# Kernel optimization log

Measured on AMD Instinct MI355X. Metric: run time of the kernel, lower is better.

Reference implementation:

```python
import math
import jax, jax.numpy as jnp
from jax import lax
import numpy as np

D_MODEL = 1024
BATCH = 32
SEQ = 256
DEPTH = 2
DEC_BATCH = 8
DEC_SEQ = 4096

GRID_W = 64
POS_BASE = 10000.0
N_DIR = 2
N_HEADS = 4
HEAD_DK = D_MODEL // (2 * N_HEADS)
HEAD_DV = D_MODEL // N_HEADS
DK = N_HEADS * HEAD_DK
DV = N_HEADS * HEAD_DV
GATE_RANK = 16
GATE_TAU = 16.0
CHUNK = 64
S5_WIDTH = D_MODEL // 2
S5_GROUP = 16
S5_GROUPS = S5_WIDTH // S5_GROUP
S5_STATE = 64
D_FF = 4 * D_MODEL
N_MOD = 6
EPS = 1e-6
SPLITS = (DK, DK, DV, DV, N_DIR * GATE_RANK, S5_WIDTH, D_MODEL, D_MODEL)
SPLIT_IDX = tuple(int(i) for i in np.cumsum(SPLITS)[:-1])
D_IN = int(sum(SPLITS))


def rms_norm(x, g):
    x32 = x.astype(jnp.float32)
    y = x32 * lax.rsqrt(jnp.mean(jnp.square(x32), -1, keepdims=True) + EPS) * g.astype(jnp.float32)
    return y.astype(x.dtype)


def grid_pos_embed(n_tokens, dim):
    rows = n_tokens // GRID_W
    r = jnp.repeat(jnp.arange(rows, dtype=jnp.float32), GRID_W)
    col = jnp.tile(jnp.arange(GRID_W, dtype=jnp.float32), rows)
    quarter = dim // 4
    omega = 1.0 / (POS_BASE ** (jnp.arange(quarter, dtype=jnp.float32) / quarter))
    ar = r[:, None] * omega
    ac = col[:, None] * omega
    return jnp.concatenate([jnp.sin(ar), jnp.cos(ar), jnp.sin(ac), jnp.cos(ac)], axis=-1)


def gla_scan(q, k, v, log_a, s0):
    B, T, H, _ = q.shape
    dv = v.shape[-1]
    n = T // CHUNK

    def blocks(a):
        return a.reshape(B, n, CHUNK, H, a.shape[-1]).transpose(1, 0, 3, 2, 4)

    qb, kb, vb, gb = blocks(q), blocks(k), blocks(v), blocks(log_a)
    cum = jnp.cumsum(gb, axis=3)
    total = cum[:, :, :, -1:, :]
    q_dec = qb * jnp.exp(cum)
    k_in = kb * jnp.exp(-cum)
    k_out = kb * jnp.exp(total - cum)
    mask = jnp.tril(jnp.ones((CHUNK, CHUNK), dtype=bool))
    scores = jnp.where(mask, jnp.einsum('nbhid,nbhjd->nbhij', q_dec, k_in), 0.0)
    o_intra = jnp.einsum('nbhij,nbhjv->nbhiv', scores, vb)

    def step(s, inp):
        qd, ko, vv, tot = inp
        o = jnp.einsum('bhid,bhdv->bhiv', qd, s)
        s = jnp.exp(tot[:, :, 0, :])[..., None] * s + jnp.einsum('bhjd,bhjv->bhdv', ko, vv)
        return s, o

    s_final, o_inter = lax.scan(step, s0, (q_dec, k_out, vb, total))
    o = (o_intra + o_inter).transpose(1, 0, 3, 2, 4).reshape(B, T, H, dv)
    return o, s_final


def gla_mixer(q, k, v, r, glr, w_gate_up, b_gate, norm_g, s0):
    B, T, _ = q.shape
    dtype = q.dtype
    f32 = jnp.float32
    qh = q.astype(f32).reshape(B, T, N_HEADS, HEAD_DK) * (HEAD_DK ** -0.5)
    kh = k.astype(f32).reshape(B, T, N_HEADS, HEAD_DK)
    vh = v.astype(f32).reshape(B, T, N_HEADS, HEAD_DV)
    z = jnp.einsum('btnr,nrk->btnk', glr.astype(f32).reshape(B, T, N_DIR, GATE_RANK),
                   w_gate_up.astype(f32)) + b_gate.astype(f32)
    log_a = (jax.nn.log_sigmoid(z) / GATE_TAU).reshape(B, T, N_DIR, N_HEADS, HEAD_DK)
    s0 = s0.astype(f32)
    o_f, s_f = gla_scan(qh, kh, vh, log_a[:, :, 0], s0[:, 0])
    flip = lambda a: jnp.flip(a, axis=1)
    o_b, s_b = gla_scan(flip(qh), flip(kh), flip(vh), flip(log_a[:, :, 1]), s0[:, 1])
    o = o_f + flip(o_b)
    o = o * lax.rsqrt(jnp.mean(jnp.square(o), -1, keepdims=True) + EPS) * norm_g.astype(f32)
    o = o.reshape(B, T, DV) * jax.nn.silu(r.astype(f32))
    return o.astype(dtype), jnp.stack([s_f, s_b], axis=1)


def _linear_recurrence(earlier, later):
    a_e, b_e = earlier
    a_l, b_l = later
    return a_l * a_e, a_l * b_e + b_l


def s5_direction(u, lam_re, lam_im, log_step, b_re, b_im, c_re, c_im, s0_re, s0_im):
    T = u.shape[1]
    lam = lax.complex(lam_re, lam_im)
    lam_bar = jnp.exp(lam * jnp.exp(log_step)[:, None])
    b_bar = ((lam_bar - 1.0) / lam)[..., None] * lax.complex(b_re, b_im)
    bu = jnp.einsum('btgn,gpn->tbgp', u.astype(jnp.complex64), b_bar)
    bu = bu.at[0].add(lam_bar * lax.complex(s0_re, s0_im))
    a = jnp.broadcast_to(lam_bar, (T, 1) + lam_bar.shape)
    _, s = lax.associative_scan(_linear_recurrence, (a, bu), axis=0)
    y = jnp.einsum('tbgp,gnp->btgn', s, lax.complex(c_re, c_im)).real
    return y, s[-1].real, s[-1].imag


def s5_mixer(u, s5_params, d, w_glu, b_glu, s0_re, s0_im):
    B, T, _ = u.shape
    f32 = jnp.float32
    u32 = u.astype(f32)
    ug = u32.reshape(B, T, S5_GROUPS, S5_GROUP)
    prm = [p_.astype(f32) for p_ in s5_params]
    s0_re = s0_re.astype(f32)
    s0_im = s0_im.astype(f32)
    y_f, f_re, f_im = s5_direction(ug, *[p_[0] for p_ in prm], s0_re[:, 0], s0_im[:, 0])
    y_b, b_re, b_im = s5_direction(jnp.flip(ug, 1), *[p_[1] for p_ in prm], s0_re[:, 1], s0_im[:, 1])
    y = (y_f + jnp.flip(y_b, 1)).reshape(B, T, S5_WIDTH) + d.astype(f32) * u32
    y = jax.nn.gelu(y)
    y = y * jax.nn.sigmoid(y @ w_glu.astype(f32) + b_glu.astype(f32))
    return y.astype(u.dtype), jnp.stack([f_re, b_re], axis=1), jnp.stack([f_im, b_im], axis=1)


def trunk_layer(x, mod, gla_s0, s5_s0_re, s5_s0_im, p):
    shift1, scale1, gate1, shift2, scale2, gate2 = jnp.split(mod[:, None, :], N_MOD, axis=-1)
    h = rms_norm(x, p["norm1_g"]) * (1 + scale1) + shift1
    q, k, v, r, glr, u, ga, gb = jnp.split(h @ p["w_in"], SPLIT_IDX, axis=-1)
    o_gla, gla_state = gla_mixer(q, k, v, r, glr, p["w_gate_up"], p["b_gate"], p["gla_norm_g"], gla_s0)
    o_s5, s5_re, s5_im = s5_mixer(u, p["s5"], p["s5_d"], p["w_glu"], p["b_glu"], s5_s0_re, s5_s0_im)
    merged = (jax.nn.sigmoid(ga) * (o_gla @ p["w_proj_gla"])
              + jax.nn.sigmoid(gb) * (o_s5 @ p["w_proj_s5"]))
    x = x + gate1 * (merged @ p["w_out"])
    h2 = rms_norm(x, p["norm2_g"]) * (1 + scale2) + shift2
    x = x + gate2 * (jnp.square(jax.nn.relu(h2 @ p["w_ff1"])) @ p["w_ff2"])
    return x, gla_state, s5_re, s5_im


def setup_inputs(seed: int = 0) -> dict:
    key = jax.random.key(seed)
    ks = iter(jax.random.split(key, 40))
    f32 = jnp.float32

    def nrm(shape, scale):
        return scale * jax.random.normal(next(ks), shape, f32)

    n_idx = jnp.arange(S5_STATE, dtype=f32)
    s5_shape = (DEPTH, N_DIR, S5_GROUPS, S5_STATE)
    return {
        "x_prompt": nrm((BATCH, SEQ, D_MODEL), 1.0),
        "x_sample": nrm((DEC_BATCH, DEC_SEQ, D_MODEL), 1.0),
        "c": nrm((DEC_BATCH, D_MODEL), 1.0),
        "cache_gla_state": nrm((DEC_BATCH, DEPTH, N_DIR, N_HEADS, HEAD_DK, HEAD_DV), 1.0),
        "state_s5_re": nrm((DEC_BATCH, DEPTH, N_DIR, S5_GROUPS, S5_STATE), 0.5),
        "state_s5_im": nrm((DEC_BATCH, DEPTH, N_DIR, S5_GROUPS, S5_STATE), 0.5),
        "c_ctx": nrm((D_MODEL,), 1.0),
        "w_mod": nrm((DEPTH, D_MODEL, N_MOD * D_MODEL), 0.5 * D_MODEL ** -0.5),
        "b_mod": nrm((DEPTH, N_MOD * D_MODEL), 0.02),
        "norm1_g": 1.0 + nrm((DEPTH, D_MODEL), 0.02),
        "w_in": nrm((DEPTH, D_MODEL, D_IN), D_MODEL ** -0.5),
        "w_gate_up": nrm((DEPTH, N_DIR, GATE_RANK, DK), GATE_RANK ** -0.5),
        "b_gate": nrm((DEPTH, N_DIR, DK), 0.1),
        "gla_norm_g": 1.0 + nrm((DEPTH, HEAD_DV), 0.02),
        "w_proj_gla": nrm((DEPTH, DV, D_MODEL), DV ** -0.5),
        "s5_lam_re": -0.5 + nrm(s5_shape, 0.01),
        "s5_lam_im": math.pi * n_idx + nrm(s5_shape, 0.01),
        "s5_log_step": jax.random.uniform(next(ks), (DEPTH, N_DIR, S5_GROUPS), f32,
                                          math.log(1e-3), math.log(1e-1)),
        "s5_b_re": nrm((DEPTH, N_DIR, S5_GROUPS, S5_STATE, S5_GROUP), (2 * S5_GROUP) ** -0.5),
        "s5_b_im": nrm((DEPTH, N_DIR, S5_GROUPS, S5_STATE, S5_GROUP), (2 * S5_GROUP) ** -0.5),
        "s5_c_re": nrm((DEPTH, N_DIR, S5_GROUPS, S5_GROUP, S5_STATE), S5_STATE ** -0.5),
        "s5_c_im": nrm((DEPTH, N_DIR, S5_GROUPS, S5_GROUP, S5_STATE), S5_STATE ** -0.5),
        "s5_d": nrm((DEPTH, S5_WIDTH), 0.5),
        "w_glu": nrm((DEPTH, S5_WIDTH, S5_WIDTH), S5_WIDTH ** -0.5),
        "b_glu": nrm((DEPTH, S5_WIDTH), 0.02),
        "w_proj_s5": nrm((DEPTH, S5_WIDTH, D_MODEL), S5_WIDTH ** -0.5),
        "w_out": nrm((DEPTH, D_MODEL, D_MODEL), D_MODEL ** -0.5),
        "norm2_g": 1.0 + nrm((DEPTH, D_MODEL), 0.02),
        "w_ff1": nrm((DEPTH, D_MODEL, D_FF), D_MODEL ** -0.5),
        "w_ff2": nrm((DEPTH, D_FF, D_MODEL), D_FF ** -0.5),
        "final_g": 1.0 + nrm((D_MODEL,), 0.02),
    }


def reference(x_prompt, x_sample, c, cache_gla_state, state_s5_re, state_s5_im, c_ctx,
              w_mod, b_mod, norm1_g, w_in, w_gate_up, b_gate, gla_norm_g, w_proj_gla,
              s5_lam_re, s5_lam_im, s5_log_step, s5_b_re, s5_b_im, s5_c_re, s5_c_im, s5_d,
              w_glu, b_glu, w_proj_s5, w_out, norm2_g, w_ff1, w_ff2, final_g):
    layers = [dict(norm1_g=norm1_g[l], w_in=w_in[l], w_gate_up=w_gate_up[l], b_gate=b_gate[l],
                   gla_norm_g=gla_norm_g[l], w_proj_gla=w_proj_gla[l],
                   s5=(s5_lam_re[l], s5_lam_im[l], s5_log_step[l], s5_b_re[l], s5_b_im[l],
                       s5_c_re[l], s5_c_im[l]),
                   s5_d=s5_d[l], w_glu=w_glu[l], b_glu=b_glu[l], w_proj_s5=w_proj_s5[l],
                   w_out=w_out[l], norm2_g=norm2_g[l], w_ff1=w_ff1[l], w_ff2=w_ff2[l])
              for l in range(DEPTH)]

    nb = x_prompt.shape[0]
    gla0 = jnp.zeros((nb, N_DIR, N_HEADS, HEAD_DK, HEAD_DV), jnp.float32)
    s50 = jnp.zeros((nb, N_DIR, S5_GROUPS, S5_STATE), jnp.float32)
    xc = x_prompt
    gla_list, s5_re_list, s5_im_list = [], [], []
    for l in range(DEPTH):
        mod_ctx = (jax.nn.silu(c_ctx) @ w_mod[l] + b_mod[l])[None]
        xc, g_st, s_re, s_im = trunk_layer(xc, mod_ctx, gla0, s50, s50, layers[l])
        gla_list.append(g_st)
        s5_re_list.append(s_re)
        s5_im_list.append(s_im)
    y_prompt = rms_norm(xc, final_g)
    new_gla_state = jnp.stack(gla_list, axis=1)
    new_s5_re = jnp.stack(s5_re_list, axis=1)
    new_s5_im = jnp.stack(s5_im_list, axis=1)

    xs = x_sample + grid_pos_embed(x_sample.shape[1], D_MODEL).astype(x_sample.dtype)
    for l in range(DEPTH):
        mod = jax.nn.silu(c) @ w_mod[l] + b_mod[l]
        xs, _, _, _ = trunk_layer(xs, mod, cache_gla_state[:, l], state_s5_re[:, l],
                                  state_s5_im[:, l], layers[l])
    y_sample = rms_norm(xs, final_g)

    return (y_prompt, y_sample, new_gla_state, new_s5_re, new_s5_im)
```

## Files before the change

kernel.hip:

```cpp
#include <hip/hip_runtime.h>
#include <hip/hip_cooperative_groups.h>
#include <cstdio>
namespace cg = cooperative_groups;

#ifndef MULTI_LAUNCH
#define MULTI_LAUNCH 0
#endif

#ifndef REP_MASK
#define REP_MASK 0
#endif
#ifndef PHASE_SEL
#define PHASE_SEL -1
#endif
#define EN(q) (PHASE_SEL < 0 || PHASE_SEL == (q))
#define LAS __attribute__((address_space(3)))
typedef unsigned short bf16_t;
typedef short bf16x8 __attribute__((ext_vector_type(8)));
typedef float f32x4 __attribute__((ext_vector_type(4)));
typedef unsigned u32x4 __attribute__((ext_vector_type(4)));
typedef unsigned u32x2 __attribute__((ext_vector_type(2)));

constexpr int NTHR = 512;
constexpr int TOK = 40960, TOKP = 8192;
// ... 108 lines not shown
        for (int b = 0; b < 2; ++b)
#pragma unroll
            for (int m = 0; m < 4; ++m)
#pragma unroll
                for (int n = 0; n < 2; ++n) acc[a][b][m][n] = (f32x4){0.f, 0.f, 0.f, 0.f};
    bf16x8 At[4][2], B0[2][2], B1[2][2];
    const char* cA = (const char*)g.A + ((size_t)cur.z * g.sA + (size_t)(cur.pm * BM + (cur.hf == 2 ? HALF : 0)) * g.lda) * 2;
    const char* cB = (const char*)g.Bt + ((size_t)cur.z * g.sB + (size_t)cur.pn * BM * K) * 2;
    PG8_STAGE(PG8_SB(0, 0), cB, voffB); PG8_STAGE(PG8_SB(0, 1), cB + hstepB, voffB); PG8_STAGE(PG8_SA(0, 0), cA, voffA); PG8_STAGE(PG8_SA(0, 1), cA + hstepA, voffA);
    if (wr == 1) PG8_BAR;
    PG8_WAIT_V(2); PG8_BAR;
    PG8_STAGE(PG8_SB(1, 0), cB + kstep, voffB); PG8_STAGE(PG8_SA(1, 0), cA + kstep, voffA); PG8_STAGE(PG8_SB(1, 1), cB + hstepB + kstep, voffB);
    PG8_WAIT_V(6); PG8_BAR;
    for (;;) {
        const bool has_next = S.next(ui + 1, nxt);
        const char* nA = has_next ? (const char*)g.A + ((size_t)nxt.z * g.sA + (size_t)(nxt.pm * BM + (nxt.hf == 2 ? HALF : 0)) * g.lda) * 2 : cA;
        const bool fullu = (cur.hf == 0);
        const char* nB = has_next ? (const char*)g.Bt + ((size_t)nxt.z * g.sB + (size_t)nxt.pn * BM * K) * 2 : cB;
        for (int t = 0; t < nt; t += 2) {
            const bool last = (t == nt - 2);
            const char* a1 = cA + (size_t)(t + 1) * kstep;
            const char* a2 = last ? nA : cA + (size_t)(t + 2) * kstep; const char* b2 = last ? nB : cB + (size_t)(t + 2) * kstep;
            const char* a3 = a2 + kstep; const char* b3 = b2 + kstep;
            PG8_LDB(B0, 0, 0); PG8_LDB(B1, 0, 1); PG8_SCHED; PG8_LDA(At, 0, 0); PG8_STAGE(PG8_SA(1, 1), a1 + hstepA, voffA);
            PG8_WAIT_V(8); PG8_WAIT_L(0); PG8_BAR; PG8_MMA(0, 0, At, B0); PG8_MMA(0, 1, At, B1); PG8_BAR; PG8_SCHED;
            if (fullu) PG8_LDA(At, 0, 1); PG8_STAGE(PG8_SB(0, 0), b2, voffB); PG8_STAGE(PG8_SB(0, 1), b2 + hstepB, voffB); PG8_STAGE(PG8_SA(0, 0), a2, voffA);
            PG8_WAIT_V(8); PG8_WAIT_L(0); PG8_BAR; if (fullu) { PG8_MMA(1, 0, At, B0); PG8_MMA(1, 1, At, B1); } PG8_BAR; PG8_SCHED;
            PG8_LDB(B0, 1, 0); PG8_LDB(B1, 1, 1); PG8_SCHED; PG8_LDA(At, 1, 0); PG8_STAGE(PG8_SA(0, 1), a2 + hstepA, voffA);
            PG8_WAIT_V(8); PG8_WAIT_L(0); PG8_BAR; PG8_MMA(0, 0, At, B0); PG8_MMA(0, 1, At, B1); PG8_BAR; PG8_SCHED;
            if (fullu) PG8_LDA(At, 1, 1); PG8_STAGE(PG8_SB(1, 0), b3, voffB); PG8_STAGE(PG8_SB(1, 1), b3 + hstepB, voffB); PG8_STAGE(PG8_SA(1, 0), a3, voffA);
            PG8_WAIT_V(8); PG8_WAIT_L(0); PG8_BAR; if (fullu) { PG8_MMA(1, 0, At, B0); PG8_MMA(1, 1, At, B1); } PG8_BAR; PG8_SCHED;
        }
        if (wr == 0) PG8_BAR;
        if (fullu) E.template tile<2>(acc, cur.z, cur.pm * BM + wr * 64 + fr, cur.pn * BM + wc * 32 + 4 * fq);
        else E.template tile<1>(acc, cur.z, cur.pm * BM + (cur.hf == 2 ? HALF : 0) + wr * 64 + fr, cur.pn * BM + wc * 32 + 4 * fq);
        if (!has_next) break;
#pragma unroll
        for (int a = 0; a < 2; ++a)
#pragma unroll
            for (int b = 0; b < 2; ++b)
#pragma unroll
                for (int m = 0; m < 4; ++m)
#pragma unroll
                    for (int n = 0; n < 2; ++n) acc[a][b][m][n] = (f32x4){0.f, 0.f, 0.f, 0.f};
        cur = nxt; cA = nA; cB = nB; ++ui;
        if (wr == 1) PG8_BAR;
    }
    PG8_WAIT_V(0);
    PG8_BAR;
#undef PG8_SA
#undef PG8_SB
#undef PG8_STAGE
#undef PG8_LDA
#undef PG8_LDB
#undef PG8_MMA
#undef PG8_WAIT_V
#undef PG8_WAIT_L
#undef PG8_BAR
#undef PG8_SCHED
}
}

#define EPI_SIMPLE_TILE() \
    template <int NAI> __device__ __forceinline__ void tile(const f32x4 (&acc)[2][2][4][2], int z, int row0, int col0) const { \
        _Pragma("unroll") for (int ai = 0; ai < NAI; ++ai) _Pragma("unroll") for (int m = 0; m < 4; ++m) _Pragma("unroll") for (int bj = 0; bj < 2; ++bj) _Pragma("unroll") for (int n = 0; n < 2; ++n) \
            (*this)(z, row0 + ai * 128 + m * 16, col0 + bj * 128 + n * 16, acc[ai][bj][m][n]); }
#define EPI_PIPE_TILE() \
    template <int NAI> __device__ __forceinline__ void tile(const f32x4 (&acc)[2][2][4][2], int z, int row0, int col0) const { \
        Pre pre; begin(row0, col0, pre); L buf[2][8]; \
        _Pragma("unroll") for (int mm = 0; mm < 2; ++mm) _Pragma("unroll") for (int bj = 0; bj < 2; ++bj) _Pragma("unroll") for (int n = 0; n < 2; ++n) load(row0 + mm * 16, col0 + bj * 128 + n * 16, buf[0][mm * 4 + bj * 2 + n]); \
        _Pragma("unroll") for (int b = 0; b < 2 * NAI; ++b) { \
            if (b < 2 * NAI - 1) { _Pragma("unroll") for (int mm = 0; mm < 2; ++mm) _Pragma("unroll") for (int bj = 0; bj < 2; ++bj) _Pragma("unroll") for (int n = 0; n < 2; ++n) \
                load(row0 + ((b + 1) >> 1) * 128 + (((b + 1) & 1) * 2 + mm) * 16, col0 + bj * 128 + n * 16, buf[(b + 1) & 1][mm * 4 + bj * 2 + n]); } \
            _Pragma("unroll") for (int mm = 0; mm < 2; ++mm) _Pragma("unroll") for (int bj = 0; bj < 2; ++bj) _Pragma("unroll") for (int n = 0; n < 2; ++n) \
                apply(row0 + (b >> 1) * 128 + ((b & 1) * 2 + mm) * 16, col0 + bj * 128 + n * 16, acc[b >> 1][bj][(b & 1) * 2 + mm][n], buf[b & 1][mm * 4 + bj * 2 + n], pre, bj * 2 + n); } }

struct EpiPartA {
    bf16_t* Q; bf16_t* Kk; bf16_t* V; bf16_t* UG; float* GLR;
    __device__ __forceinline__ void operator()(int, int row, int col, f32x4 v) const {
        if (col < 512) store4bf(Q + (size_t)row * 512 + col, v);
        else if (col < 1024) store4bf(Kk + (size_t)row * 512 + (col - 512), v);
        else if (col < 2048) store4bf(V + (size_t)row * 1024 + (col - 1024), v);
        else if (col < 2304) { const int c = col - 2048; if (c < 32) *(f32x4*)(GLR + (size_t)row * 32 + c) = v; }
        else { const int c = col - 2304, g = c >> 4, n = c & 15, chunk = row >> 5, j = row & 31; store4bf(UG + ((size_t)(g * 1280 + chunk) * 768 + j * 16 + n), v); }
    }
    EPI_SIMPLE_TILE()
};
struct EpiE { float* E; __device__ __forceinline__ void operator()(int z, int row, int col, f32x4 v) const { *(f32x4*)(E + ((size_t)(z * 1280 + row) * 256 + col)) = v; } EPI_SIMPLE_TILE() };
struct EpiY {
    bf16_t* YB;
    __device__ __forceinline__ void operator()(int z, int row, int col, f32x4 v) const {
        const int tok = row * 32 + (col >> 4), ch = z * 16 + (col & 15);
        f32x4 o;
#pragma unroll
        for (int e = 0; e < 4; ++e) { const float x = v[e]; o[e] = x * sigmoidf_(1.5957691216f * (x + 0.044715f * x * x * x)); }
        store4bf(YB + (size_t)tok * 512 + ch, o);
    }
    EPI_SIMPLE_TILE()
};
struct EpiGLU {
    const bf16_t* YB; bf16_t* OS5; const float* bglu;
    typedef u32x2 L; struct Pre { f32x4 b[4]; };
    __device__ __forceinline__ void begin(int, int col0, Pre& pr) const {
#pragma unroll
        for (int k = 0; k < 4; ++k) pr.b[k] = *(const f32x4*)(bglu + col0 + (k >> 1) * 128 + (k & 1) * 16); }
    __device__ __forceinline__ void load(int row, int col, L& l) const { l = *(const u32x2*)(YB + (size_t)row * 512 + col); }
    __device__ __forceinline__ void apply(int row, int col, f32x4 v, const L& l, const Pre& pr, int k) const {
        const f32x4 y = (f32x4){bflo(l.x), bfhi(l.x), bflo(l.y), bfhi(l.y)}; f32x4 o;
#pragma unroll
        for (int e = 0; e < 4; ++e) o[e] = y[e] * sigmoidf_(v[e] + pr.b[k][e]);
        store4bf(OS5 + (size_t)row * 512 + col, o); }
    EPI_PIPE_TILE()
};
struct EpiPartB {
    bf16_t* R; bf16_t* GA; bf16_t* GB;
    __device__ __forceinline__ void operator()(int, int row, int col, f32x4 v) const {
        f32x4 s;
#pragma unroll
        for (int e = 0; e < 4; ++e) s[e] = sigmoidf_(v[e]);
        if (col < 1024) { store4bf(R + (size_t)row * 1024 + col, v * s); }
        else if (col < 2048) store4bf(GA + (size_t)row * 1024 + (col - 1024), s);
        else store4bf(GB + (size_t)row * 1024 + (col - 2048), s);
    }
    EPI_SIMPLE_TILE()
};
struct EpiProj1 { const bf16_t* GA; bf16_t* T1;
    typedef u32x2 L; struct Pre { int dummy; };
    __device__ __forceinline__ void begin(int, int, Pre&) const {}
    __device__ __forceinline__ void load(int row, int col, L& l) const { l = *(const u32x2*)(GA + (size_t)row * 1024 + col); }
    __device__ __forceinline__ void apply(int row, int col, f32x4 v, const L& l, const Pre&, int) const {
        const f32x4 g = (f32x4){bflo(l.x), bfhi(l.x), bflo(l.y), bfhi(l.y)}; store4bf(T1 + (size_t)row * 1024 + col, g * v); }
    EPI_PIPE_TILE()
};
struct EpiProj2 { const bf16_t* GB; bf16_t* T1;
    struct L { u32x2 t, g; }; struct Pre { int dummy; };
    __device__ __forceinline__ void begin(int, int, Pre&) const {}
    __device__ __forceinline__ void load(int row, int col, L& l) const { const size_t o = (size_t)row * 1024 + col; l.t = *(const u32x2*)(T1 + o); l.g = *(const u32x2*)(GB + o); }
    __device__ __forceinline__ void apply(int row, int col, f32x4 v, const L& l, const Pre&, int) const {
        const f32x4 g = (f32x4){bflo(l.g.x), bfhi(l.g.x), bflo(l.g.y), bfhi(l.g.y)}, t = (f32x4){bflo(l.t.x), bfhi(l.t.x), bflo(l.t.y), bfhi(l.t.y)};
        store4bf(T1 + (size_t)row * 1024 + col, t + g * v); }
    EPI_PIPE_TILE()
};
struct EpiDelta { bf16_t* Dl; const float* gate;
    template <int NAI> __device__ __forceinline__ void tile(const f32x4 (&acc)[2][2][4][2], int, int row0, int col0) const {
        const float* gp = gate + (size_t)mod_index(row0) * 6144 + col0; f32x4 g[2][2];
#pragma unroll
        for (int bj = 0; bj < 2; ++bj)
#pragma unroll
            for (int n = 0; n < 2; ++n) g[bj][n] = *(const f32x4*)(gp + bj * 128 + n * 16);
#pragma unroll
        for (int ai = 0; ai < NAI; ++ai)
#pragma unroll
            for (int m = 0; m < 4; ++m)
#pragma unroll
                for (int bj = 0; bj < 2; ++bj)
#pragma unroll
                    for (int n = 0; n < 2; ++n) store4bf(Dl + (size_t)(row0 + ai * 128 + m * 16) * 1024 + col0 + bj * 128 + n * 16, g[bj][n] * acc[ai][bj][m][n]);
    } };
struct EpiFF1 { bf16_t* H;
    __device__ __forceinline__ void operator()(int, int row, int col, f32x4 v) const {
        f32x4 o;
#pragma unroll
        for (int e = 0; e < 4; ++e) { const float r = fmaxf(v[e], 0.f); o[e] = r * r; }
        store4bf(H + (size_t)row * 4096 + col, o); }
    EPI_SIMPLE_TILE()
};

struct ConvJob { const float* src; int ld, K, c0, nvalid, ndst; bf16_t* dst; float scale; };
__device__ __forceinline__ bool conv_job(const P& p, int l, int j, ConvJob& J) {
    bf16_t* W = (bf16_t*)(p.ws + WS_W);
    const float* win = p.in[lnd(10)] + (size_t)l * 1024 * 5664;
    J.scale = 1.0f;
    switch (j) {
        case 0: J = {win, 5664, 1024, 0, 512, 512, W + W_A / 2, 0.08838834764831845f}; break;
        case 1: J = {win, 5664, 1024, 512, 512, 512, W + W_A / 2 + (size_t)512 * 1024, 1.f}; break;
        case 2: J = {win, 5664, 1024, 1024, 1024, 1024, W + W_A / 2 + (size_t)1024 * 1024, 1.f}; break;
        case 3: J = {win, 5664, 1024, 3072, 32, 256, W + W_A / 2 + (size_t)2048 * 1024, 1.f}; break;
        case 4: J = {win, 5664, 1024, 3104, 512, 512, W + W_A / 2 + (size_t)2304 * 1024, 1.f}; break;
        case 5: J = {win, 5664, 1024, 2048, 1024, 1024, W + W_B / 2, 1.f}; break;
        case 6: J = {win, 5664, 1024, 3616, 1024, 1024, W + W_B / 2 + (size_t)1024 * 1024, 1.f}; break;
        case 7: J = {win, 5664, 1024, 4640, 1024, 1024, W + W_B / 2 + (size_t)2048 * 1024, 1.f}; break;
        case 8: J = {p.in[lnd(14)] + (size_t)l * 1024 * 1024, 1024, 1024, 0, 1024, 1024, W + W_PG / 2, 1.f}; break;
        case 9: J = {p.in[lnd(23)] + (size_t)l * 512 * 512, 512, 512, 0, 512, 512, W + W_GLU / 2, 1.f}; break;
        case 10: J = {p.in[lnd(25)] + (size_t)l * 512 * 1024, 1024, 512, 0, 1024, 1024, W + W_PS / 2, 1.f}; break;
        case 11: J = {p.in[lnd(26)] + (size_t)l * 1024 * 1024, 1024, 1024, 0, 1024, 1024, W + W_OUT / 2, 1.f}; break;
        case 12: J = {p.in[lnd(28)] + (size_t)l * 1024 * 4096, 4096, 1024, 0, 4096, 4096, W + W_1 / 2, 1.f}; break;
        case 13: J = {p.in[lnd(29)] + (size_t)l * 4096 * 1024, 1024, 4096, 0, 1024, 1024, W + W_2 / 2, 1.f}; break;
        default: return false;
    }
    return true;
}
constexpr int CONV_TILES = 2112;
__device__ __forceinline__ void conv_tile(const P& p, int l, int tile, LAS float* sT) {
    const int tid = tid_();
    ConvJob J; int j = 0, rem = tile;
    for (; j < 14; ++j) { conv_job(p, l, j, J); const int nt = (J.ndst / 64) * (J.K / 128); if (rem < nt) break; rem -= nt; }
    const int kts = J.K / 128, ntile = rem / kts, ktile = rem % kts, n0 = ntile * 64, k0 = ktile * 128;
    {
        const int kk = tid >> 4, c4 = (tid & 15) * 4; f32x4 v[4];
#pragma unroll
        for (int i = 0; i < 4; ++i) { v[i] = (f32x4){0.f, 0.f, 0.f, 0.f};
            if (n0 + c4 < J.nvalid) v[i] = *(const f32x4*)(J.src + (size_t)(k0 + kk + 32 * i) * J.ld + J.c0 + n0 + c4); }
#pragma unroll
        for (int i = 0; i < 4; ++i)
#pragma unroll
            for (int e = 0; e < 4; ++e) sT[(c4 + e) * 129 + kk + 32 * i] = v[i][e] * J.scale;
    }
    __syncthreads();
    {
        const int n = tid >> 3, ks = (tid & 7) * 16;
        const LAS float* sp = sT + n * 129 + ks;
#pragma unroll
        for (int hh = 0; hh < 2; ++hh) { u32x4 w; const LAS float* q = sp + 8 * hh;
            w.x = pk_bf16(q[0], q[1]); w.y = pk_bf16(q[2], q[3]); w.z = pk_bf16(q[4], q[5]); w.w = pk_bf16(q[6], q[7]);
            *(u32x4*)(J.dst + (size_t)(n0 + n) * J.K + k0 + ks + 8 * hh) = w; }
    }
}

__device__ __forceinline__ void mod_task(const P& p, int m, LAS float* sm) {
    const int tid = tid_(), l = m / 192, colbase = (m % 192) * 32, cl = tid & 31, ks = tid >> 5;
    LAS float* SC = sm; LAS float* RED = sm + 9216;
    for (int i = tid; i < 9216; i += NTHR) { const int j = i >> 10, k = i & 1023; const float c = (j == 0) ? p.in[lnd(6)][k] : p.in[lnd(2)][(j - 1) * 1024 + k]; SC[i] = c * sigmoidf_(c); }
    __syncthreads();
    float acc[9];
#pragma unroll
    for (int j = 0; j < 9; ++j) acc[j] = 0.f;
    const float* w = p.in[lnd(7)] + (size_t)l * 1024 * 6144 + colbase + cl;
    for (int k8 = 0; k8 < 64; k8 += 16) { float wv[16];
#pragma unroll
        for (int u = 0; u < 16; ++u) wv[u] = w[(size_t)(ks * 64 + k8 + u) * 6144];
#pragma unroll
        for (int u = 0; u < 16; ++u)
#pragma unroll
            for (int j = 0; j < 9; ++j) acc[j] += SC[j * 1024 + ks * 64 + k8 + u] * wv[u]; }
#pragma unroll
    for (int j = 0; j < 9; ++j) RED[(ks * 9 + j) * 32 + cl] = acc[j];
    __syncthreads();
    if (tid < 288) { const int j = tid >> 5, c = tid & 31; float s = 0.f;
#pragma unroll
        for (int q = 0; q < 16; ++q) s += RED[(q * 9 + j) * 32 + c];
        float* mod = (float*)(p.ws + WS_MOD);
        mod[((size_t)l * 9 + j) * 6144 + colbase + c] = s + p.in[lnd(8)][(size_t)l * 6144 + colbase + c]; }
}

// ... 79 lines not shown
#pragma unroll
                for (int m = 0; m < 16; ++m) v[m] += k[m]; }
            if (j == t) {
#pragma unroll
                for (int m = 0; m < 16; ++m) v[m] += (m == n) ? dsk : 0.f; }
            u32x4 w; w.x = pk_bf16(v[0], v[1]); w.y = pk_bf16(v[2], v[3]); w.z = pk_bf16(v[4], v[5]); w.w = pk_bf16(v[6], v[7]); *(u32x4*)(mr + j * 16) = w;
            u32x4 x; x.x = pk_bf16(v[8], v[9]); x.y = pk_bf16(v[10], v[11]); x.z = pk_bf16(v[12], v[13]); x.w = pk_bf16(v[14], v[15]); *(u32x4*)(mr + j * 16 + 8) = x;
        }
    }
}

__device__ __forceinline__ void phase_prep(const P& p, int l, LAS unsigned char* lds) {
    LAS float* sm = (LAS float*)lds;
    const int nmod = (l == 0) ? 384 : 0, total = 128 + nmod + CONV_TILES;
    for (int task = bid_(); task < total; task += gridDim.x) {
        if (task < 128) s5_mats(p, l, task, sm);
        else if (task < 128 + nmod) mod_task(p, task - 128, sm);
        else conv_tile(p, l, task - 128 - nmod, sm);
        __syncthreads();
    }
}

__device__ __forceinline__ void norm_row_write(const f32x4 (&x)[4], const float* g, const float* mod, int shoff, int scoff, bf16_t* hrow, int lane) {
    float ss = 0.f;
#pragma unroll
    for (int i = 0; i < 4; ++i) ss += x[i][0] * x[i][0] + x[i][1] * x[i][1] + x[i][2] * x[i][2] + x[i][3] * x[i][3];
    ss = wave_sum(ss);
    const float rstd = rsqrtf(ss * (1.0f / 1024.0f) + 1e-6f);
#pragma unroll
    for (int i = 0; i < 4; ++i) { const int d = i * 256 + lane * 4; const f32x4 gg = *(const f32x4*)(g + d), sc = *(const f32x4*)(mod + scoff + d), sh = *(const f32x4*)(mod + shoff + d);
        f32x4 h;
#pragma unroll
        for (int e = 0; e < 4; ++e) h[e] = x[i][e] * rstd * gg[e] * (1.f + sc[e]) + sh[e];
        store4bf(hrow + d, h); }
}
__device__ __forceinline__ void phase_norm(const P& p, int l, int which) {
    const int lane = tid_() & 63, gw = bid_() * 8 + (tid_() >> 6), nw = gridDim.x * 8;
    const float* g = (which == 1 ? p.in[lnd(9)] : p.in[lnd(27)]) + (size_t)l * 1024;
    const float* modl = (const float*)(p.ws + WS_MOD) + (size_t)l * 9 * 6144;
    const int shoff = which == 1 ? 0 : 3072, scoff = which == 1 ? 1024 : 4096;
    bf16_t* H = (bf16_t*)(p.ws + WS_R2); float* X = p.out;
    if (which == 1 && l == 0) {
        for (int item = gw; item < 4096 + 8192; item += nw) {
            if (item < 4096) {
                const int n = item; const float rr = (float)(n >> 6), cc = (float)(n & 63); f32x4 pe[4];
#pragma unroll
                for (int e = 0; e < 4; ++e) { const float om = expf(-(float)(lane * 4 + e) * (9.210340371976184f / 256.0f)); float s, c; sincosf(rr * om, &s, &c); pe[0][e] = s; pe[1][e] = c; sincosf(cc * om, &s, &c); pe[2][e] = s; pe[3][e] = c; }
                for (int b0 = 0; b0 < 8; b0 += 2) { f32x4 x[2][4];
#pragma unroll
                    for (int r = 0; r < 2; ++r) { const float* src = p.in[lnd(1)] + ((size_t)(b0 + r) * 4096 + n) * 1024;
#pragma unroll
                        for (int i = 0; i < 4; ++i) x[r][i] = *(const f32x4*)(src + i * 256 + lane * 4); }
#pragma unroll
                    for (int r = 0; r < 2; ++r) { const int row = TOKP + (b0 + r) * 4096 + n;
#pragma unroll
                        for (int i = 0; i < 4; ++i) { x[r][i] = x[r][i] + pe[i]; *(f32x4*)(X + (size_t)row * 1024 + i * 256 + lane * 4) = x[r][i]; }
                        norm_row_write(x[r], g, modl + (size_t)(1 + b0 + r) * 6144, shoff, scoff, H + (size_t)row * 1024, lane); } }
            } else { const int row = item - 4096; const float* src = p.in[lnd(0)] + (size_t)row * 1024; f32x4 x[4];
#pragma unroll
                for (int i = 0; i < 4; ++i) { x[i] = *(const f32x4*)(src + i * 256 + lane * 4); *(f32x4*)(X + (size_t)row * 1024 + i * 256 + lane * 4) = x[i]; }
                norm_row_write(x, g, modl, shoff, scoff, H + (size_t)row * 1024, lane); }
        }
    } else {
        const bf16_t* DL = (const bf16_t*)(p.ws + (which == 1 ? WS_R2 : WS_R3));
        for (int row0 = gw; row0 < TOK; row0 += 4 * nw) {
            f32x4 x[4][4]; u32x2 dv[4][4];
#pragma unroll
// ... 319 lines not shown
    if (threadIdx.x == 0) {
        unsigned* bar = b.bar;
        __builtin_amdgcn_s_waitcnt(0);
        unsigned nloc = b.st[0], nx = b.st[1];
        if (nloc == 0u) { xcd_barrier_complete(bar, b.x, nloc, nx); b.st[0] = nloc; b.st[1] = nx; }
        const unsigned old = xb_add(&bar[XB_XSUB(b.x)], 1u);
        const unsigned gen = old / nloc;
        if (old + 1u == (gen + 1u) * nloc) {
            __builtin_amdgcn_fence(__ATOMIC_RELEASE, "agent");
            asm volatile("s_waitcnt vmcnt(0)" ::: "memory");
            const unsigned og = xb_add(&bar[XB_TOP], 1u);
            const unsigned tg = og / nx;
            if (og + 1u == (tg + 1u) * nx) xb_add(&bar[XB_TOPGEN], 1u);
            else XB_SPIN(xb_ld(&bar[XB_TOPGEN]) == tg, bar);
            __builtin_amdgcn_fence(__ATOMIC_ACQUIRE, "agent");
            xb_add(&bar[XB_XGEN(b.x)], 1u);
            asm volatile("s_waitcnt vmcnt(0)" ::: "memory");
        } else {
            XB_SPIN(xb_ld(&bar[XB_XGEN(b.x)]) == gen, bar);
            __builtin_amdgcn_fence(__ATOMIC_ACQUIRE, "agent");
            asm volatile("s_waitcnt vmcnt(0)" ::: "memory");
        }
    }
    __syncthreads();
}

__device__ __forceinline__ void run_phase(const P& p, int ph, LAS unsigned char* lds) {
    if (ph == 2 * PPL) { if (EN(34)) phase_final(p); return; }
    const int l = ph / PPL, q = ph % PPL;
    unsigned char* ws = p.ws; bf16_t* W = (bf16_t*)(ws + WS_W);
    const int G = gridDim.x, c = bid_();
    pg8::Order S;
    switch (q) {
        case 0: if (EN(0)) phase_prep(p, l, lds); break;
        case 1: if (EN(1)) phase_norm(p, l, 1); break;
        case 2: if (EN(2)) { pg8::Gemm g{(const bf16_t*)(ws + WS_R2), W + W_A / 2, TOK, 2816, 1024, 1024, 0, 0, 1}; S.init(TOK, 2816, 1, G, c);
            EpiPartA E{(bf16_t*)(ws + WS_R3), (bf16_t*)(ws + WS_R3) + (size_t)TOK * 512, (bf16_t*)(ws + WS_R4), (bf16_t*)(ws + WS_R5), (float*)(ws + WS_GLR)};
            pg8::gemm_phase(lds, g, S, E); } break;
        case 3: if (EN(3)) { pg8::Gemm g{(const bf16_t*)(ws + WS_R5), (const bf16_t*)(ws + WS_EMAT), 1280, 256, 512, 768, (size_t)1280 * 768, (size_t)256 * 512, 32}; S.init(1280, 256, 32, G, c);
            EpiE E{(float*)(ws + WS_E)}; pg8::gemm_phase(lds, g, S, E); } break;
        case 4: if (EN(4)) phase_s5scan(p, l); break;
        case 5: if (EN(5)) { pg8::Gemm g{(const bf16_t*)(ws + WS_R5), (const bf16_t*)(ws + WS_R1), 1280, 512, 768, 768, (size_t)1280 * 768, (size_t)512 * 768, 32}; S.init(1280, 512, 32, G, c);
            EpiY E{(bf16_t*)(ws + WS_E)}; pg8::gemm_phase(lds, g, S, E); } break;
        case 6: if (EN(6)) { pg8::Gemm g{(const bf16_t*)(ws + WS_E), W + W_GLU / 2, TOK, 512, 512, 512, 0, 0, 1}; S.init(TOK, 512, 1, G, c);
            EpiGLU E{(const bf16_t*)(ws + WS_E), (bf16_t*)(ws + WS_R6), p.in[lnd(24)] + (size_t)l * 512}; pg8::gemm_phase(lds, g, S, E); } break;
        case 7: if (EN(7)) phase_glapre(p, l, lds); break;
        case 8: if (EN(8)) phase_gla(p, l, lds); break;
        case 9: if (EN(9)) { pg8::Gemm g{(const bf16_t*)(ws + WS_R2), W + W_B / 2, TOK, 3072, 1024, 1024, 0, 0, 1}; S.init(TOK, 3072, 1, G, c);
            EpiPartB E{(bf16_t*)(ws + WS_R3), (bf16_t*)(ws + WS_R4), (bf16_t*)(ws + WS_R5)}; pg8::gemm_phase(lds, g, S, E); } break;
        case 10: if (EN(10)) phase_glapost(p, l); break;
        case 11: if (EN(11)) { pg8::Gemm g{(const bf16_t*)(ws + WS_R1), W + W_PG / 2, TOK, 1024, 1024, 1024, 0, 0, 1}; S.init(TOK, 1024, 1, G, c);
              EpiProj1 E{(const bf16_t*)(ws + WS_R4), (bf16_t*)(ws + WS_R2)}; pg8::gemm_phase(lds, g, S, E); } break;
        case 12: if (EN(12)) { pg8::Gemm g{(const bf16_t*)(ws + WS_R6), W + W_PS / 2, TOK, 1024, 512, 512, 0, 0, 1}; S.init(TOK, 1024, 1, G, c);
              EpiProj2 E{(const bf16_t*)(ws + WS_R5), (bf16_t*)(ws + WS_R2)}; pg8::gemm_phase(lds, g, S, E); } break;
        case 13: if (EN(13)) { pg8::Gemm g{(const bf16_t*)(ws + WS_R2), W + W_OUT / 2, TOK, 1024, 1024, 1024, 0, 0, 1}; S.init(TOK, 1024, 1, G, c);
            EpiDelta E{(bf16_t*)(ws + WS_R3), (const float*)(ws + WS_MOD) + (size_t)l * 9 * 6144 + 2048}; pg8::gemm_phase(lds, g, S, E); } break;
        case 14: if (EN(14)) phase_norm(p, l, 2); break;
        case 15: if (EN(15)) { pg8::Gemm g{(const bf16_t*)(ws + WS_R2), W + W_1 / 2, TOK, 4096, 1024, 1024, 0, 0, 1}; S.init(TOK, 4096, 1, G, c);
            EpiFF1 E{(bf16_t*)(ws + WS_HID)}; pg8::gemm_phase(lds, g, S, E); } break;
        case 16: if (EN(16)) { pg8::Gemm g{(const bf16_t*)(ws + WS_HID), W + W_2 / 2, TOK, 1024, 4096, 4096, 0, 0, 1}; S.init(TOK, 1024, 1, G, c);
            EpiDelta E{(bf16_t*)(ws + WS_R2), (const float*)(ws + WS_MOD) + (size_t)l * 9 * 6144 + 5120}; pg8::gemm_phase(lds, g, S, E); } break;
        default: break;
    }
}

__global__ void __launch_bounds__(NTHR, 2) fwd_megakernel(P p) {
    extern __shared__ __attribute__((aligned(16))) unsigned char lds_raw[];
    LAS unsigned char* lds = (LAS unsigned char*)lds_raw;
#if MULTI_LAUNCH
    for (int ph = p.ph_lo; ph < p.ph_hi; ++ph) run_phase(p, ph, lds);
#else
    cg::grid_group grid = cg::this_grid();
    if (p.ph_lo < 0) grid.sync();
    volatile LAS unsigned* stw = (volatile LAS unsigned*)(lds + LDS_BYTES - 16);
    if (threadIdx.x < 4) stw[threadIdx.x] = 0u;
    __syncthreads();
    const XcdBarrier bar = xcd_barrier_post((unsigned*)(p.ws + WS_BAR), stw);
    for (int ph = p.ph_lo; ph < p.ph_hi; ++ph) {
        run_phase(p, ph, lds);
#if REP_MASK
        if (ph < 2 * PPL && ((REP_MASK >> (ph % PPL)) & 1)) {
            xcd_barrier(bar);
            if ((ph % PPL) == 12) { run_phase(p, ph - 1, lds); }
            run_phase(p, ph, lds);
        }
#endif
        if (ph + 1 < p.ph_hi && (ph % PPL) != 11) xcd_barrier(bar);
    }
#endif
}

extern "C" void kernel_launch(void* const* d_in, const int* in_sizes, int n_in, void* d_out, int out_size, void* d_ws, size_t ws_size, hipStream_t stream) {
    static int grid = 0;
    if (grid == 0) {
        if (n_in != 31 || ws_size < WS_END) { fprintf(stderr, "kernel_launch: unexpected n_in %d or ws_size %zu (< %zu)\n", n_in, ws_size, (size_t)WS_END); grid = -1; return; }
        int dev = 0, cus = 0, per_cu = 0;
        hipGetDevice(&dev);
        hipDeviceGetAttribute(&cus, hipDeviceAttributeMultiprocessorCount, dev);
        if (hipFuncSetAttribute((const void*)fwd_megakernel, hipFuncAttributeMaxDynamicSharedMemorySize, LDS_BYTES) != hipSuccess) { fprintf(stderr, "kernel_launch: hipFuncSetAttribute failed\n"); grid = -1; return; }
        hipOccupancyMaxActiveBlocksPerMultiprocessor(&per_cu, (const void*)fwd_megakernel, NTHR, LDS_BYTES);
        (void)hipGetLastError();
        if (per_cu < 1) fprintf(stderr, "kernel_launch: occupancy query says %d blocks per CU\n", per_cu);
        grid = cus > 0 ? cus : 256;
    }
    if (grid < 0) return;
    P p{};
    for (int i = 0; i < 31; ++i) p.in[i] = (const float*)d_in[i];
    p.out = (float*)d_out; p.ws = (unsigned char*)d_ws;
#if MULTI_LAUNCH
    for (int ph = 0; ph < NPHASE; ++ph) { p.ph_lo = ph; p.ph_hi = ph + 1; hipLaunchKernelGGL(fwd_megakernel, dim3(grid), dim3(NTHR), LDS_BYTES, stream, p); }
#else
    p.ph_lo = 0; p.ph_hi = NPHASE;
    (void)hipMemsetAsync((char*)d_ws + WS_BAR, 0, XCD_BAR_WORDS * sizeof(unsigned), stream);
    void* args[] = {&p};
    hipError_t e = hipLaunchCooperativeKernel((const void*)fwd_megakernel, dim3(grid), dim3(NTHR), args, LDS_BYTES, stream);
    if (e != hipSuccess) fprintf(stderr, "cooperative launch failed: %s (grid %d)\n", hipGetErrorString(e), grid);
#endif
}
```

Before: 5.242 ms.

## Permute weight columns so epilogues write 16-byte pairs, merge prep and norm phases

The weight conversion now permutes output columns so that each lane's two n-fragments map to 8 adjacent columns. GEMM epilogues can then emit one 16-byte bf16 store in place of two 8-byte stores, and the offsets in the GLU, Delta and PartA/PartB epilogues are adjusted to match. For the second layer, phase_norm moves into phase 0 to drop one grid barrier, and the norm output is written with nontemporal stores. The column permutation must match everywhere, and moving the norm assumes phase_prep and phase_norm have no cross-block dependency.

```diff
diff --git a/kernel.hip b/kernel.hip
--- a/kernel.hip
+++ b/kernel.hip
@@ -164,8 +164,8 @@
             PG8_WAIT_V(8); PG8_WAIT_L(0); PG8_BAR; if (fullu) { PG8_MMA(1, 0, At, B0); PG8_MMA(1, 1, At, B1); } PG8_BAR; PG8_SCHED;
         }
         if (wr == 0) PG8_BAR;
-        if (fullu) E.template tile<2>(acc, cur.z, cur.pm * BM + wr * 64 + fr, cur.pn * BM + wc * 32 + 4 * fq);
-        else E.template tile<1>(acc, cur.z, cur.pm * BM + (cur.hf == 2 ? HALF : 0) + wr * 64 + fr, cur.pn * BM + wc * 32 + 4 * fq);
+        if (fullu) E.template tile<2>(acc, cur.z, cur.pm * BM + wr * 64 + fr, cur.pn * BM + wc * 32 + (Epi::PERM ? 8 : 4) * fq);
+        else E.template tile<1>(acc, cur.z, cur.pm * BM + (cur.hf == 2 ? HALF : 0) + wr * 64 + fr, cur.pn * BM + wc * 32 + (Epi::PERM ? 8 : 4) * fq);
         if (!has_next) break;
 #pragma unroll
         for (int a = 0; a < 2; ++a)
@@ -194,29 +194,37 @@
 }
 
 #define EPI_SIMPLE_TILE() \
+    static constexpr bool PERM = false; \
     template <int NAI> __device__ __forceinline__ void tile(const f32x4 (&acc)[2][2][4][2], int z, int row0, int col0) const { \
         _Pragma("unroll") for (int ai = 0; ai < NAI; ++ai) _Pragma("unroll") for (int m = 0; m < 4; ++m) _Pragma("unroll") for (int bj = 0; bj < 2; ++bj) _Pragma("unroll") for (int n = 0; n < 2; ++n) \
             (*this)(z, row0 + ai * 128 + m * 16, col0 + bj * 128 + n * 16, acc[ai][bj][m][n]); }
+#define EPI_PAIR_TILE() \
+    static constexpr bool PERM = true; \
+    template <int NAI> __device__ __forceinline__ void tile(const f32x4 (&acc)[2][2][4][2], int z, int row0, int col0) const { \
+        _Pragma("unroll") for (int ai = 0; ai < NAI; ++ai) _Pragma("unroll") for (int m = 0; m < 4; ++m) _Pragma("unroll") for (int bj = 0; bj < 2; ++bj) \
+            pair(row0 + ai * 128 + m * 16, col0 + bj * 128, acc[ai][bj][m][0], acc[ai][bj][m][1]); }
 #define EPI_PIPE_TILE() \
+    static constexpr bool PERM = true; \
     template <int NAI> __device__ __forceinline__ void tile(const f32x4 (&acc)[2][2][4][2], int z, int row0, int col0) const { \
         Pre pre; begin(row0, col0, pre); L buf[2][8]; \
-        _Pragma("unroll") for (int mm = 0; mm < 2; ++mm) _Pragma("unroll") for (int bj = 0; bj < 2; ++bj) _Pragma("unroll") for (int n = 0; n < 2; ++n) load(row0 + mm * 16, col0 + bj * 128 + n * 16, buf[0][mm * 4 + bj * 2 + n]); \
+        _Pragma("unroll") for (int mm = 0; mm < 2; ++mm) _Pragma("unroll") for (int bj = 0; bj < 2; ++bj) _Pragma("unroll") for (int n = 0; n < 2; ++n) load(row0 + mm * 16, col0 + bj * 128 + n * 4, buf[0][mm * 4 + bj * 2 + n]); \
         _Pragma("unroll") for (int b = 0; b < 2 * NAI; ++b) { \
             if (b < 2 * NAI - 1) { _Pragma("unroll") for (int mm = 0; mm < 2; ++mm) _Pragma("unroll") for (int bj = 0; bj < 2; ++bj) _Pragma("unroll") for (int n = 0; n < 2; ++n) \
-                load(row0 + ((b + 1) >> 1) * 128 + (((b + 1) & 1) * 2 + mm) * 16, col0 + bj * 128 + n * 16, buf[(b + 1) & 1][mm * 4 + bj * 2 + n]); } \
+                load(row0 + ((b + 1) >> 1) * 128 + (((b + 1) & 1) * 2 + mm) * 16, col0 + bj * 128 + n * 4, buf[(b + 1) & 1][mm * 4 + bj * 2 + n]); } \
             _Pragma("unroll") for (int mm = 0; mm < 2; ++mm) _Pragma("unroll") for (int bj = 0; bj < 2; ++bj) _Pragma("unroll") for (int n = 0; n < 2; ++n) \
-                apply(row0 + (b >> 1) * 128 + ((b & 1) * 2 + mm) * 16, col0 + bj * 128 + n * 16, acc[b >> 1][bj][(b & 1) * 2 + mm][n], buf[b & 1][mm * 4 + bj * 2 + n], pre, bj * 2 + n); } }
+                apply(row0 + (b >> 1) * 128 + ((b & 1) * 2 + mm) * 16, col0 + bj * 128 + n * 4, acc[b >> 1][bj][(b & 1) * 2 + mm][n], buf[b & 1][mm * 4 + bj * 2 + n], pre, bj * 2 + n); } }
+__device__ __forceinline__ void store8bf(bf16_t* ptr, f32x4 a, f32x4 b) { u32x4 w; w.x = pk_bf16(a[0], a[1]); w.y = pk_bf16(a[2], a[3]); w.z = pk_bf16(b[0], b[1]); w.w = pk_bf16(b[2], b[3]); *(u32x4*)ptr = w; }
 
 struct EpiPartA {
     bf16_t* Q; bf16_t* Kk; bf16_t* V; bf16_t* UG; float* GLR;
-    __device__ __forceinline__ void operator()(int, int row, int col, f32x4 v) const {
-        if (col < 512) store4bf(Q + (size_t)row * 512 + col, v);
-        else if (col < 1024) store4bf(Kk + (size_t)row * 512 + (col - 512), v);
-        else if (col < 2048) store4bf(V + (size_t)row * 1024 + (col - 1024), v);
-        else if (col < 2304) { const int c = col - 2048; if (c < 32) *(f32x4*)(GLR + (size_t)row * 32 + c) = v; }
-        else { const int c = col - 2304, g = c >> 4, n = c & 15, chunk = row >> 5, j = row & 31; store4bf(UG + ((size_t)(g * 1280 + chunk) * 768 + j * 16 + n), v); }
-    }
-    EPI_SIMPLE_TILE()
+    __device__ __forceinline__ void pair(int row, int col, f32x4 a, f32x4 b) const {
+        if (col < 512) store8bf(Q + (size_t)row * 512 + col, a, b);
+        else if (col < 1024) store8bf(Kk + (size_t)row * 512 + (col - 512), a, b);
+        else if (col < 2048) store8bf(V + (size_t)row * 1024 + (col - 1024), a, b);
+        else if (col < 2304) { const int c = col - 2048; if (c < 32) { *(f32x4*)(GLR + (size_t)row * 32 + c) = a; *(f32x4*)(GLR + (size_t)row * 32 + c + 4) = b; } }
+        else { const int c = col - 2304, g = c >> 4, n = c & 15, chunk = row >> 5, j = row & 31; store8bf(UG + ((size_t)(g * 1280 + chunk) * 768 + j * 16 + n), a, b); }
+    }
+    EPI_PAIR_TILE()
 };
 struct EpiE { float* E; __device__ __forceinline__ void operator()(int z, int row, int col, f32x4 v) const { *(f32x4*)(E + ((size_t)(z * 1280 + row) * 256 + col)) = v; } EPI_SIMPLE_TILE() };
 struct EpiY {
@@ -235,7 +243,7 @@
     typedef u32x2 L; struct Pre { f32x4 b[4]; };
     __device__ __forceinline__ void begin(int, int col0, Pre& pr) const {
 #pragma unroll
-        for (int k = 0; k < 4; ++k) pr.b[k] = *(const f32x4*)(bglu + col0 + (k >> 1) * 128 + (k & 1) * 16); }
+        for (int k = 0; k < 4; ++k) pr.b[k] = *(const f32x4*)(bglu + col0 + (k >> 1) * 128 + (k & 1) * 4); }
     __device__ __forceinline__ void load(int row, int col, L& l) const { l = *(const u32x2*)(YB + (size_t)row * 512 + col); }
     __device__ __forceinline__ void apply(int row, int col, f32x4 v, const L& l, const Pre& pr, int k) const {
         const f32x4 y = (f32x4){bflo(l.x), bfhi(l.x), bflo(l.y), bfhi(l.y)}; f32x4 o;
@@ -246,15 +254,15 @@
 };
 struct EpiPartB {
     bf16_t* R; bf16_t* GA; bf16_t* GB;
-    __device__ __forceinline__ void operator()(int, int row, int col, f32x4 v) const {
-        f32x4 s;
-#pragma unroll
-        for (int e = 0; e < 4; ++e) s[e] = sigmoidf_(v[e]);
-        if (col < 1024) { store4bf(R + (size_t)row * 1024 + col, v * s); }
-        else if (col < 2048) store4bf(GA + (size_t)row * 1024 + (col - 1024), s);
-        else store4bf(GB + (size_t)row * 1024 + (col - 2048), s);
-    }
-    EPI_SIMPLE_TILE()
+    __device__ __forceinline__ void pair(int row, int col, f32x4 a, f32x4 b) const {
+        f32x4 sa, sb;
+#pragma unroll
+        for (int e = 0; e < 4; ++e) { sa[e] = sigmoidf_(a[e]); sb[e] = sigmoidf_(b[e]); }
+        if (col < 1024) store8bf(R + (size_t)row * 1024 + col, a * sa, b * sb);
+        else if (col < 2048) store8bf(GA + (size_t)row * 1024 + (col - 1024), sa, sb);
+        else store8bf(GB + (size_t)row * 1024 + (col - 2048), sa, sb);
+    }
+    EPI_PAIR_TILE()
 };
 struct EpiProj1 { const bf16_t* GA; bf16_t* T1;
     typedef u32x2 L; struct Pre { int dummy; };
@@ -274,28 +282,27 @@
     EPI_PIPE_TILE()
 };
 struct EpiDelta { bf16_t* Dl; const float* gate;
+    static constexpr bool PERM = true;
     template <int NAI> __device__ __forceinline__ void tile(const f32x4 (&acc)[2][2][4][2], int, int row0, int col0) const {
         const float* gp = gate + (size_t)mod_index(row0) * 6144 + col0; f32x4 g[2][2];
 #pragma unroll
         for (int bj = 0; bj < 2; ++bj)
 #pragma unroll
-            for (int n = 0; n < 2; ++n) g[bj][n] = *(const f32x4*)(gp + bj * 128 + n * 16);
+            for (int n = 0; n < 2; ++n) g[bj][n] = *(const f32x4*)(gp + bj * 128 + n * 4);
 #pragma unroll
         for (int ai = 0; ai < NAI; ++ai)
 #pragma unroll
             for (int m = 0; m < 4; ++m)
 #pragma unroll
-                for (int bj = 0; bj < 2; ++bj)
-#pragma unroll
-                    for (int n = 0; n < 2; ++n) store4bf(Dl + (size_t)(row0 + ai * 128 + m * 16) * 1024 + col0 + bj * 128 + n * 16, g[bj][n] * acc[ai][bj][m][n]);
+                for (int bj = 0; bj < 2; ++bj) store8bf(Dl + (size_t)(row0 + ai * 128 + m * 16) * 1024 + col0 + bj * 128, g[bj][0] * acc[ai][bj][m][0], g[bj][1] * acc[ai][bj][m][1]);
     } };
 struct EpiFF1 { bf16_t* H;
-    __device__ __forceinline__ void operator()(int, int row, int col, f32x4 v) const {
-        f32x4 o;
-#pragma unroll
-        for (int e = 0; e < 4; ++e) { const float r = fmaxf(v[e], 0.f); o[e] = r * r; }
-        store4bf(H + (size_t)row * 4096 + col, o); }
-    EPI_SIMPLE_TILE()
+    __device__ __forceinline__ void pair(int row, int col, f32x4 a, f32x4 b) const {
+        f32x4 oa, ob;
+#pragma unroll
+        for (int e = 0; e < 4; ++e) { const float ra = fmaxf(a[e], 0.f), rb = fmaxf(b[e], 0.f); oa[e] = ra * ra; ob[e] = rb * rb; }
+        store8bf(H + (size_t)row * 4096 + col, oa, ob); }
+    EPI_PAIR_TILE()
 };
 
 struct ConvJob { const float* src; int ld, K, c0, nvalid, ndst; bf16_t* dst; float scale; };
@@ -341,7 +348,8 @@
     __syncthreads();
     {
         const int n = tid >> 3, ks = (tid & 7) * 16;
-        const LAS float* sp = sT + n * 129 + ks;
+        const int rho = n & 31, nsrc = (n & ~31) + 8 * ((rho & 15) >> 2) + 4 * (rho >> 4) + (rho & 3);
+        const LAS float* sp = sT + nsrc * 129 + ks;
 #pragma unroll
         for (int hh = 0; hh < 2; ++hh) { u32x4 w; const LAS float* q = sp + 8 * hh;
             w.x = pk_bf16(q[0], q[1]); w.y = pk_bf16(q[2], q[3]); w.z = pk_bf16(q[4], q[5]); w.w = pk_bf16(q[6], q[7]);
@@ -487,7 +495,7 @@
         f32x4 h;
 #pragma unroll
         for (int e = 0; e < 4; ++e) h[e] = x[i][e] * rstd * gg[e] * (1.f + sc[e]) + sh[e];
-        store4bf(hrow + d, h); }
+        { u32x2 w; w.x = pk_bf16(h[0], h[1]); w.y = pk_bf16(h[2], h[3]); __builtin_nontemporal_store(w, (u32x2*)(hrow + d)); } }
 }
 __device__ __forceinline__ void phase_norm(const P& p, int l, int which) {
     const int lane = tid_() & 63, gw = bid_() * 8 + (tid_() >> 6), nw = gridDim.x * 8;
@@ -873,8 +881,8 @@
     const int G = gridDim.x, c = bid_();
     pg8::Order S;
     switch (q) {
-        case 0: if (EN(0)) phase_prep(p, l, lds); break;
-        case 1: if (EN(1)) phase_norm(p, l, 1); break;
+        case 0: if (EN(0)) { phase_prep(p, l, lds); if (l == 1) phase_norm(p, l, 1); } break;
+        case 1: if (EN(1)) { if (l == 0) phase_norm(p, l, 1); } break;
         case 2: if (EN(2)) { pg8::Gemm g{(const bf16_t*)(ws + WS_R2), W + W_A / 2, TOK, 2816, 1024, 1024, 0, 0, 1}; S.init(TOK, 2816, 1, G, c);
             EpiPartA E{(bf16_t*)(ws + WS_R3), (bf16_t*)(ws + WS_R3) + (size_t)TOK * 512, (bf16_t*)(ws + WS_R4), (bf16_t*)(ws + WS_R5), (float*)(ws + WS_GLR)};
             pg8::gemm_phase(lds, g, S, E); } break;
@@ -926,7 +934,7 @@
             run_phase(p, ph, lds);
         }
 #endif
-        if (ph + 1 < p.ph_hi && (ph % PPL) != 11) xcd_barrier(bar);
+        if (ph + 1 < p.ph_hi && (ph % PPL) != 11 && ph != PPL) xcd_barrier(bar);
     }
 #endif
 }
```

New measurement: 5.021 ms. 1.04x faster.
